# Kernel tuning notes

Measured on AMD Instinct MI355X. Metric: run time of the kernel, lower is better.

The kernel has to match this reference:

```python
import jax, jax.numpy as jnp
from jax import lax

D_MODEL = 1024
BATCH = 8
SEQ = 2048
DEPTH = 2
DEC_BATCH = 128
DEC_SEQ = 8
PAST_LEN = 16384

N_BRANCH = 4
W_BR = D_MODEL // 2
POOL_WINDOWS = (2, 4, 8, 16)
N_POOL_GROUPS = 4
POOL_GW = W_BR // N_POOL_GROUPS
POOL_PREV = max(POOL_WINDOWS) - 1
SCONV_K = 3
CCONV_K = 31
CHUNK = 128
N_SGU_GROUPS = 4
SGU_GW = W_BR // N_SGU_GROUPS
N_MEM = 256
N_XHEADS = 4
XHEAD_DIM = D_MODEL // N_XHEADS
D_FF = 4 * D_MODEL
EPS = 1e-6
SPLIT_POINTS = (W_BR, 2 * W_BR, 3 * W_BR, 4 * W_BR, 6 * W_BR, 8 * W_BR)
PROJ_W = 8 * W_BR + N_BRANCH * D_MODEL


def rmsnorm(x, g):
    xf = x.astype(jnp.float32)
    y = xf * lax.rsqrt(jnp.mean(xf * xf, axis=-1, keepdims=True) + EPS)
    return (y * g.astype(jnp.float32)).astype(x.dtype)


def layernorm(x, g, b):
    xf = x.astype(jnp.float32)
    xc = xf - jnp.mean(xf, axis=-1, keepdims=True)
    var = jnp.mean(xc * xc, axis=-1, keepdims=True)
    y = xc * lax.rsqrt(var + EPS) * g.astype(jnp.float32) + b.astype(jnp.float32)
    return y.astype(x.dtype)


def pool_mix(ext, pos0, pool_w, pool_scale):
    L = ext.shape[1] - POOL_PREV
    ef = ext.astype(jnp.float32)
    c = jnp.cumsum(ef, axis=1)
    c = jnp.concatenate([jnp.zeros_like(c[:, :1]), c], axis=1)
    pos = pos0 + jnp.arange(L)
    outs = []
    for g, w in enumerate(POOL_WINDOWS):
        sl = slice(g * POOL_GW, (g + 1) * POOL_GW)
        win_sum = c[:, POOL_PREV + 1:, sl] - c[:, POOL_PREV + 1 - w:POOL_PREV + 1 - w + L, sl]
        cnt = jnp.minimum(pos + 1, w).astype(jnp.float32)[None, :, None]
        p = win_sum / cnt - ef[:, POOL_PREV:, sl]
        outs.append(p.astype(pool_w.dtype) @ pool_w[g])
    return jnp.concatenate(outs, axis=-1) * pool_scale


def causal_dwconv(ext, w):
    C = ext.shape[-1]
    return lax.conv_general_dilated(ext, w[:, None, :].astype(ext.dtype), window_strides=(1,), padding='VALID',
                                    dimension_numbers=('NWC', 'WIO', 'NWC'), feature_group_count=C)


def chunk_spatial_mix(v, w_s, b_s):
    Bn, L, _ = v.shape
    Lp = -(-L // CHUNK) * CHUNK
    vp = jnp.pad(v, ((0, 0), (0, Lp - L), (0, 0))).reshape(Bn, Lp // CHUNK, CHUNK, N_SGU_GROUPS, SGU_GW)
    causal = jnp.tril(jnp.ones((CHUNK, CHUNK), dtype=bool))
    ws = jnp.where(causal[None], w_s, jnp.zeros_like(w_s))
    s = jnp.einsum('gts,bnsgc->bntgc', ws, vp) + jnp.transpose(b_s)[None, None, :, :, None]
    return s.reshape(Bn, Lp, W_BR)[:, :L]


def mixer_block(h, pool_prev, sconv_prev, cconv_prev, pos0, w_in, pool_w, pool_scale, sconv_w,
                sgu_ln_g, sgu_ln_b, sgu_w, sgu_b, cconv_w, cconv_b, cconv_ln_g, cconv_ln_b,
                w_branch, b_gate, w_mix_out):
    Bn, L, _ = h.shape
    z = h @ w_in
    a_u, b_h, b_b, b_c, c_uv, d_in, g_in = jnp.split(z, SPLIT_POINTS, axis=-1)
    pool_ext = jnp.concatenate([pool_prev, a_u], axis=1)
    a_out = pool_mix(pool_ext, pos0, pool_w, pool_scale)
    new_pool = pool_ext[:, -POOL_PREV:]
    sc_ext = jnp.concatenate([sconv_prev, b_c * b_h], axis=1)
    b_out = b_b * causal_dwconv(sc_ext, sconv_w)
    new_sconv = sc_ext[:, -(SCONV_K - 1):]
    c_u, c_v = jnp.split(jax.nn.gelu(c_uv), 2, axis=-1)
    c_vn = layernorm(c_v, sgu_ln_g, sgu_ln_b)
    c_out = c_u * chunk_spatial_mix(c_vn, sgu_w, sgu_b)
    d_a, d_b = jnp.split(d_in, 2, axis=-1)
    cc_ext = jnp.concatenate([cconv_prev, d_a * jax.nn.sigmoid(d_b)], axis=1)
    d_c = causal_dwconv(cc_ext, cconv_w) + cconv_b
    d_out = jax.nn.silu(layernorm(d_c, cconv_ln_g, cconv_ln_b))
    new_cconv = cc_ext[:, -(CCONV_K - 1):]
    branches = jnp.stack([a_out, b_out, c_out, d_out], axis=2)
    proj = jnp.einsum('blkw,kwd->blkd', branches, w_branch)
    gates = jax.nn.sigmoid(g_in.reshape(Bn, L, N_BRANCH, D_MODEL) + b_gate)
    merged = jnp.sum(gates * proj, axis=2)
    return merged @ w_mix_out, new_pool, new_sconv, new_cconv, c_vn


def mem_kv(mem, g, w_k, w_v):
    Bn = mem.shape[0]
    m = rmsnorm(mem, g)
    k = (m @ w_k).reshape(Bn, N_MEM, N_XHEADS, XHEAD_DIM)
    v = (m @ w_v).reshape(Bn, N_MEM, N_XHEADS, XHEAD_DIM)
    return k, v


def cross_attend(h, k, v, w_q, w_o):
    Bn, L, _ = h.shape
    q = (h @ w_q).reshape(Bn, L, N_XHEADS, XHEAD_DIM)
    s = jnp.einsum('blhd,bmhd->bhlm', q, k).astype(jnp.float32) * (XHEAD_DIM ** -0.5)
    p = jax.nn.softmax(s, axis=-1).astype(v.dtype)
    o = jnp.einsum('bhlm,bmhd->blhd', p, v).reshape(Bn, L, D_MODEL)
    return o @ w_o


def sq_relu_mlp(h, w1, w2):
    return jnp.square(jax.nn.relu(h @ w1)) @ w2


def run_trunk(x, pool_prev, sconv_prev, cconv_prev, mem_k, mem_v, pos0, P):
    pools, sconvs, cconvs, vs = [], [], [], []
    for l in range(DEPTH):
        h = rmsnorm(x, P['norm_mix_g'][l])
        m, npool, nsc, ncc, vn = mixer_block(
            h, pool_prev[l], sconv_prev[l], cconv_prev[l], pos0,
            P['w_in'][l], P['pool_w'][l], P['pool_scale'][l], P['sconv_w'][l],
            P['sgu_ln_g'][l], P['sgu_ln_b'][l], P['sgu_w'][l], P['sgu_b'][l],
            P['cconv_w'][l], P['cconv_b'][l], P['cconv_ln_g'][l], P['cconv_ln_b'][l],
            P['w_branch'][l], P['b_gate'][l], P['w_mix_out'][l])
        x = x + m
        x = x + cross_attend(rmsnorm(x, P['norm_x_g'][l]), mem_k[l], mem_v[l], P['w_xq'][l], P['w_xo'][l])
        x = x + sq_relu_mlp(rmsnorm(x, P['norm_ffn_g'][l]), P['w_ff1'][l], P['w_ff2'][l])
        pools.append(npool)
        sconvs.append(nsc)
        cconvs.append(ncc)
        vs.append(vn)
    return rmsnorm(x, P['norm_f_g']), pools, sconvs, cconvs, vs


def setup_inputs(seed: int = 0) -> dict:
    key = jax.random.key(seed)
    ks = iter(jax.random.split(key, 48))
    def nrm(shape, scale):
        return scale * jax.random.normal(next(ks), shape, jnp.float32)
    def gain(shape):
        return 1.0 + 0.05 * jax.random.normal(next(ks), shape, jnp.float32)
    dD = D_MODEL ** -0.5
    return {
        'x_prompt': nrm((BATCH, SEQ, D_MODEL), 1.0),
        'x_sample': nrm((DEC_BATCH, DEC_SEQ, D_MODEL), 1.0),
        'state_pool': nrm((DEPTH, DEC_BATCH, POOL_PREV, W_BR), 1.0),
        'state_sconv': nrm((DEPTH, DEC_BATCH, SCONV_K - 1, W_BR), 1.0),
        'state_cconv': nrm((DEPTH, DEC_BATCH, CCONV_K - 1, W_BR), 0.5),
        'cache_mem_k': nrm((DEPTH, DEC_BATCH, N_MEM, N_XHEADS, XHEAD_DIM), 1.0),
        'cache_mem_v': nrm((DEPTH, DEC_BATCH, N_MEM, N_XHEADS, XHEAD_DIM), 1.0),
        'mem_prompt': nrm((BATCH, N_MEM, D_MODEL), 1.0),
        'norm_mix_g': gain((DEPTH, D_MODEL)),
        'w_in': nrm((DEPTH, D_MODEL, PROJ_W), dD),
        'pool_w': nrm((DEPTH, N_POOL_GROUPS, POOL_GW, POOL_GW), POOL_GW ** -0.5),
        'pool_scale': 1.0 + 0.1 * jax.random.normal(next(ks), (DEPTH, W_BR), jnp.float32),
        'sconv_w': nrm((DEPTH, SCONV_K, W_BR), SCONV_K ** -0.5),
        'sgu_ln_g': gain((DEPTH, W_BR)),
        'sgu_ln_b': nrm((DEPTH, W_BR), 0.02),
        'sgu_w': nrm((DEPTH, N_SGU_GROUPS, CHUNK, CHUNK), CHUNK ** -0.5),
        'sgu_b': 1.0 + 0.02 * jax.random.normal(next(ks), (DEPTH, N_SGU_GROUPS, CHUNK), jnp.float32),
        'cconv_w': nrm((DEPTH, CCONV_K, W_BR), CCONV_K ** -0.5),
        'cconv_b': nrm((DEPTH, W_BR), 0.02),
        'cconv_ln_g': gain((DEPTH, W_BR)),
        'cconv_ln_b': nrm((DEPTH, W_BR), 0.02),
        'w_branch': nrm((DEPTH, N_BRANCH, W_BR, D_MODEL), W_BR ** -0.5),
        'b_gate': nrm((DEPTH, N_BRANCH, D_MODEL), 0.02),
        'w_mix_out': nrm((DEPTH, D_MODEL, D_MODEL), dD),
        'norm_x_g': gain((DEPTH, D_MODEL)),
        'norm_mem_g': gain((DEPTH, D_MODEL)),
        'w_xq': nrm((DEPTH, D_MODEL, D_MODEL), dD),
        'w_xk': nrm((DEPTH, D_MODEL, D_MODEL), dD),
        'w_xv': nrm((DEPTH, D_MODEL, D_MODEL), dD),
        'w_xo': nrm((DEPTH, D_MODEL, D_MODEL), dD),
        'norm_ffn_g': gain((DEPTH, D_MODEL)),
        'w_ff1': nrm((DEPTH, D_MODEL, D_FF), dD),
        'w_ff2': nrm((DEPTH, D_FF, D_MODEL), D_FF ** -0.5),
        'norm_f_g': gain((D_MODEL,)),
    }


def reference(x_prompt, x_sample, state_pool, state_sconv, state_cconv, cache_mem_k, cache_mem_v, mem_prompt,
              norm_mix_g, w_in, pool_w, pool_scale, sconv_w, sgu_ln_g, sgu_ln_b, sgu_w, sgu_b,
              cconv_w, cconv_b, cconv_ln_g, cconv_ln_b, w_branch, b_gate, w_mix_out,
              norm_x_g, norm_mem_g, w_xq, w_xk, w_xv, w_xo, norm_ffn_g, w_ff1, w_ff2, norm_f_g):
    P = {'norm_mix_g': norm_mix_g, 'w_in': w_in, 'pool_w': pool_w, 'pool_scale': pool_scale,
         'sconv_w': sconv_w, 'sgu_ln_g': sgu_ln_g, 'sgu_ln_b': sgu_ln_b, 'sgu_w': sgu_w, 'sgu_b': sgu_b,
         'cconv_w': cconv_w, 'cconv_b': cconv_b, 'cconv_ln_g': cconv_ln_g, 'cconv_ln_b': cconv_ln_b,
         'w_branch': w_branch, 'b_gate': b_gate, 'w_mix_out': w_mix_out, 'norm_x_g': norm_x_g,
         'w_xq': w_xq, 'w_xo': w_xo, 'norm_ffn_g': norm_ffn_g, 'w_ff1': w_ff1, 'w_ff2': w_ff2,
         'norm_f_g': norm_f_g}
    dt = x_prompt.dtype
    kv = [mem_kv(mem_prompt, norm_mem_g[l], w_xk[l], w_xv[l]) for l in range(DEPTH)]
    mem_k_prompt = jnp.stack([k for k, _ in kv])
    mem_v_prompt = jnp.stack([v for _, v in kv])
    zp = jnp.zeros((DEPTH, BATCH, POOL_PREV, W_BR), dt)
    zs = jnp.zeros((DEPTH, BATCH, SCONV_K - 1, W_BR), dt)
    zc = jnp.zeros((DEPTH, BATCH, CCONV_K - 1, W_BR), dt)
    y_prompt, pool_p, sconv_p, cconv_p, _ = run_trunk(x_prompt, zp, zs, zc, mem_k_prompt, mem_v_prompt, 0, P)
    y_sample, pool_s, sconv_s, cconv_s, v_s = run_trunk(x_sample, state_pool, state_sconv, state_cconv,
                                                        cache_mem_k, cache_mem_v, PAST_LEN, P)
    new_pool_prompt = jnp.stack(pool_p)
    new_sconv_prompt = jnp.stack(sconv_p)
    new_cconv_prompt = jnp.stack(cconv_p)
    new_pool_sample = jnp.stack(pool_s)
    new_sconv_sample = jnp.stack(sconv_s)
    new_cconv_sample = jnp.stack(cconv_s)
    sgu_v_sample = jnp.stack(v_s)
    return (y_prompt, y_sample, new_pool_prompt, new_sconv_prompt, new_cconv_prompt, mem_k_prompt, mem_v_prompt,
            new_pool_sample, new_sconv_sample, new_cconv_sample, sgu_v_sample)
```

## Files before the change

### kernel.hip

```cpp
#include <hip/hip_runtime.h>
#include <hip/hip_cooperative_groups.h>
#include <cstdio>
#include <cstdint>
namespace cg = cooperative_groups;
#ifndef PROBE_G
#define PROBE_G -1
#endif
#ifndef PROBE_C
#define PROBE_C 0
#endif
#ifndef PROBE_S
#define PROBE_S 0
#endif
#ifndef PROBE_A
#define PROBE_A 0
#endif
#ifndef PROBE_B
#define PROBE_B 0
#endif
#ifndef EN_SGU
#define EN_SGU 1
#endif
#ifndef EN_CP
#define EN_CP 1
// ... 733 lines not shown
                    if (r < RB) { hist = 15; col = 0; kk = r; } else if (r < RBB) { hist = 2; col = 512; kk = r - RB; } else if (r < RD) { hist = 0; col = 1024; kk = r - RBB; } else { hist = 30; col = 2560; kk = r - RD; }
                    const int t = tt0 - hist + kk;
                    if (t >= 0) vb[i] = *(const u32x4*)(Z + (size_t)(rowbase + t) * ZP + col + cc8);
                }
            }
#pragma unroll
            for (int i = 0; i < HB; ++i) {
                const int c = tid + 512 * (h * HB + i), r = c >> 6, cc8 = (c & 63) * 8;
                if (c < NR * 64) *(u32x4*)(tile + r * WBR + cc8) = vb[i];
            }
        }
    }
    __syncthreads();
    if (lastp) {
#pragma unroll 1
        for (int c = tid; c < NR * 64; c += 512) {
            const int r = c >> 6, cc8 = (c & 63) * 8;
            if (r < RBB || r >= RD) {
                int hist, kk, nc; size_t ob;
                if (r < RB) { hist = 15; kk = r; nc = 15; ob = O_POOLP + ((size_t)l * NB + b) * 15 * WBR; }
                else if (r < RBB) { hist = 2; kk = r - RB; nc = 2; ob = O_SCP + ((size_t)l * NB + b) * 2 * WBR; }
                else { hist = 30; kk = r - RD; nc = 30; ob = O_CCP + ((size_t)l * NB + b) * 30 * WBR; }
                const int ci = (tt0 - hist + kk) - (SEQ - nc);
                if (ci >= 0) { const u32x4 v = *(const u32x4*)(tile + r * WBR + cc8); float* o = out_of(p) + ob + (size_t)ci * WBR + cc8;
                    *(f32x4*)o = (f32x4){bf_lo(v.x), bf_hi(v.x), bf_lo(v.y), bf_hi(v.y)}; *(f32x4*)(o + 4) = (f32x4){bf_lo(v.z), bf_hi(v.z), bf_lo(v.w), bf_hi(v.w)}; }
            }
        }
    }
    float oA[NT], oB[NT];
    switch (wave >> 1) {
        case 0: pool_compute_h<2>(tile + RA * WBR, ch, tt0, oA); break;
        case 1: pool_compute_h<4>(tile + RA * WBR, ch, tt0, oA); break;
        case 2: pool_compute_h<8>(tile + RA * WBR, ch, tt0, oA); break;
        default: pool_compute_h<16>(tile + RA * WBR, ch, tt0, oA); break;
    }
    {
        const bf16_t* tb = tile + RB * WBR; const bf16_t* tbb = tile + RBB * WBR;
#pragma unroll
        for (int j = 0; j < NT; ++j) {
            const float c = cc.sw0 * ldh(tb, j * WBR + ch) + cc.sw1 * ldh(tb, (j + 1) * WBR + ch) + cc.sw2 * ldh(tb, (j + 2) * WBR + ch);
            oB[j] = ldh(tbb, j * WBR + ch) * c;
        }
    }
    float a[NT];
#pragma unroll
    for (int j = 0; j < NT; ++j) a[j] = cc.cb;
    {
        const bf16_t* td = tile + RD * WBR;
#pragma unroll
        for (int k = 0; k < NT + 30; ++k) {
            const float v = ldh(td, k * WBR + ch);
#pragma unroll
            for (int j = 0; j < NT; ++j) { const int tap = k - j; if (tap >= 0 && tap <= 30) a[j] += cc.cw[tap] * v; }
        }
    }
    {
        float v[2 * NT];
#pragma unroll
        for (int j = 0; j < NT; ++j) { v[2 * j] = a[j]; v[2 * j + 1] = a[j] * a[j]; }
        XReduce<2 * NT, 32>::run(v, lane);
        const int idx = lane >> 1;
        if ((lane & 1) == 0) red[((idx >> 1) * 8 + wave) * 2 + (idx & 1)] = v[0];
    }
    __syncthreads();
#pragma unroll
    for (int j = 0; j < NT; ++j) {
        const f32x4* rp = (const f32x4*)(red + j * 16); const f32x4 r0 = rp[0], r1 = rp[1], r2 = rp[2], r3 = rp[3];
        const float s1 = (r0[0] + r0[2]) + (r1[0] + r1[2]) + (r2[0] + r2[2]) + (r3[0] + r3[2]), s2 = (r0[1] + r0[3]) + (r1[1] + r1[3]) + (r2[1] + r2[3]) + (r3[1] + r3[3]);
        const float mean = s1 * (1.f / 512.f), var = fmaxf(s2 * (1.f / 512.f) - mean * mean, 0.f), rstd = __builtin_amdgcn_rsqf(var + EPS);
        const float y = (a[j] - mean) * rstd * cc.lng + cc.lnb;
        tile[(0 * NT + j) * WBR + ch] = (bf16_t)(pk_bf16(oA[j], 0.f) & 0xffffu);
        tile[(1 * NT + j) * WBR + ch] = (bf16_t)(pk_bf16(oB[j], 0.f) & 0xffffu);
        tile[(2 * NT + j) * WBR + ch] = (bf16_t)(pk_bf16(y * sigmoidf_(y), 0.f) & 0xffffu);
    }
    __syncthreads();
    {
        bf16_t* BRb = (bf16_t*)(ws_of(p) + WS_BR) + (size_t)row0 * 2048;
#pragma unroll
        for (int q = 0; q < 6; ++q) {
            const int idx = tid + 512 * q, br = idx >> 10, j = (idx >> 6) & 15, c8 = (idx & 63) * 8;
            const u32x4 v = *(const u32x4*)(tile + (br * NT + j) * WBR + c8);
            *(u32x4*)(BRb + (size_t)j * 2048 + (br == 2 ? 1536 : br * 512) + c8) = v;
        }
    }
    __syncthreads();
}

DI void sgu_item(const Params& p, int l, int it, unsigned char* lds) {
    const int tid = opaque_tid(), lane = tid & 63, wave = __builtin_amdgcn_readfirstlane(tid >> 6);
    const int g = it & 3, chunk = (it >> 2) & 15, b = it >> 6;
    const int rowbase = b * SEQ + chunk * 128;
    const bf16_t* Z = (const bf16_t*)(ws_of(p) + WS_Z);
    bf16_t* vnT = (bf16_t*)lds;
    float* Sb = (float*)(lds + 36864);
    {
        u32x4 v[16];
#pragma unroll
        for (int r = 0; r < 16; ++r) v[r] = *(const u32x4*)(Z + (size_t)(rowbase + wave * 16 + r) * ZP + 2048 + lane * 8);
        float s1[16], s2[16];
#pragma unroll
        for (int r = 0; r < 16; ++r) {
            const float x[8] = {bf_lo(v[r].x), bf_hi(v[r].x), bf_lo(v[r].y), bf_hi(v[r].y), bf_lo(v[r].z), bf_hi(v[r].z), bf_lo(v[r].w), bf_hi(v[r].w)};
            float a = 0.f, q = 0.f;
#pragma unroll
            for (int i = 0; i < 8; ++i) { a += x[i]; q += x[i] * x[i]; }
            s1[r] = a; s2[r] = q;
        }
        {
            float vv[32];
#pragma unroll
            for (int r = 0; r < 16; ++r) { vv[2 * r] = s1[r]; vv[2 * r + 1] = s2[r]; }
            XReduce<32, 32>::run(vv, lane);
            float* sb = (float*)(lds + LDS_MISC + 1024) + wave * 32;
            if ((lane & 1) == 0) sb[lane >> 1] = vv[0];
            asm volatile("s_waitcnt lgkmcnt(0)" ::: "memory");
#pragma unroll
            for (int r = 0; r < 16; ++r) { s1[r] = sb[2 * r]; s2[r] = sb[2 * r + 1]; }
            asm volatile("" ::: "memory");
        }
        if ((lane >> 4) == g) {
            const int c0 = (lane & 15) * 8;
            const f32x4 gA = *(const f32x4*)(p.in[13] + l * WBR + lane * 8), gB = *(const f32x4*)(p.in[13] + l * WBR + lane * 8 + 4);
            const f32x4 bA = *(const f32x4*)(p.in[14] + l * WBR + lane * 8), bB = *(const f32x4*)(p.in[14] + l * WBR + lane * 8 + 4);
            const float gg[8] = {gA.x, gA.y, gA.z, gA.w, gB.x, gB.y, gB.z, gB.w}, bb[8] = {bA.x, bA.y, bA.z, bA.w, bB.x, bB.y, bB.z, bB.w};
#pragma unroll
            for (int r = 0; r < 16; ++r) {
                const int s = wave * 16 + r;
                const float mean = s1[r] * (1.f / 512.f), var = fmaxf(s2[r] * (1.f / 512.f) - mean * mean, 0.f), rstd = __builtin_amdgcn_rsqf(var + EPS);
                const float x[8] = {bf_lo(v[r].x), bf_hi(v[r].x), bf_lo(v[r].y), bf_hi(v[r].y), bf_lo(v[r].z), bf_hi(v[r].z), bf_lo(v[r].w), bf_hi(v[r].w)};
#pragma unroll
                for (int i = 0; i < 8; ++i) { const float y = (x[i] - mean) * rstd * gg[i] + bb[i]; vnT[(c0 + i) * 136 + s] = (bf16_t)(pk_bf16(y, 0.f) & 0xffffu); }
            }
        }
    }
    __syncthreads();
    {
        const int fr = lane & 15, kq = lane >> 4;
        f32x4 acc[8];
#pragma unroll
        for (int cb = 0; cb < 8; ++cb) acc[cb] = (f32x4){0.f, 0.f, 0.f, 0.f};
        const bf16_t* Wt = (const bf16_t*)(ws_of(p) + WS_SGUW) + ((size_t)l * 4 + g) * 16384 + (size_t)(wave * 16 + fr) * 128 + kq * 8;
        const int nks = (wave >> 1) + 1;
        for (int ks = 0; ks < nks; ++ks) {
            const bf16x8 a = *(const bf16x8*)(Wt + ks * 32);
#pragma unroll
            for (int cb = 0; cb < 8; ++cb) {
                const bf16x8 bfr = *(const bf16x8*)(vnT + (cb * 16 + fr) * 136 + ks * 32 + kq * 8);
                acc[cb] = __builtin_amdgcn_mfma_f32_16x16x32_bf16(a, bfr, acc[cb], 0, 0, 0);
            }
        }
        const float* bs = p.in[16] + ((size_t)l * 4 + g) * 128;
#pragma unroll
        for (int j = 0; j < 4; ++j) {
            const int t = wave * 16 + kq * 4 + j; const float bt = bs[t];
#pragma unroll
            for (int cb = 0; cb < 8; ++cb) Sb[t * 132 + cb * 16 + fr] = acc[cb][j] + bt;
        }
    }
    __syncthreads();
    {
        bf16_t* BR2 = (bf16_t*)(ws_of(p) + WS_BR) + 1024 + g * 128;
        u32x4 cu[4];
#pragma unroll
        for (int q = 0; q < 4; ++q) { const int idx = tid + 512 * q, t = idx >> 4, c8 = (idx & 15) * 8; cu[q] = *(const u32x4*)(Z + (size_t)(rowbase + t) * ZP + 1536 + g * 128 + c8); }
#pragma unroll
        for (int q = 0; q < 4; ++q) {
            const int idx = tid + 512 * q, t = idx >> 4, c8 = (idx & 15) * 8;
            const f32x4 sa = *(const f32x4*)(Sb + t * 132 + c8), sb = *(const f32x4*)(Sb + t * 132 + c8 + 4); const u32x4 u = cu[q]; u32x4 w;
            w.x = pk_bf16(bf_lo(u.x) * sa[0], bf_hi(u.x) * sa[1]); w.y = pk_bf16(bf_lo(u.y) * sa[2], bf_hi(u.y) * sa[3]);
            w.z = pk_bf16(bf_lo(u.z) * sb[0], bf_hi(u.z) * sb[1]); w.w = pk_bf16(bf_lo(u.w) * sb[2], bf_hi(u.w) * sb[3]);
            *(u32x4*)(BR2 + (size_t)(rowbase + t) * 2048 + c8) = w;
        }
    }
    __syncthreads();
}

DI void branch_phase(const Params& p, int l, unsigned char* lds, int G, int mask) {
    const int tid = opaque_tid(), lane = tid & 63, wave = __builtin_amdgcn_readfirstlane(tid >> 6);
    float* red = (float*)(lds + LDS_MISC); float* tile = (float*)lds;
    if (mask & 1) {
        const int bid = opaque_bid();
        if (G == 256) {
            if (bid < 128) { if (EN_SGU) sgu_item(p, l, bid * 4, lds); }
            else for (int k = 0; k < 3; ++k) { if (EN_SGU) sgu_item(p, l, (bid - 128) * 4 + 1 + k, lds); }
        } else for (int it = bid; it < 512; it += G) { if (EN_SGU) sgu_item(p, l, it, lds); }
    }
    if (!(mask & 2)) return;
    ConvConst cc;
#pragma unroll
    for (int t = 0; t < 31; ++t) cc.cw[t] = p.in[17][((size_t)l * 31 + t) * WBR + tid];
    cc.cb = p.in[18][l * WBR + tid]; cc.lng = p.in[19][l * WBR + tid]; cc.lnb = p.in[20][l * WBR + tid];
    cc.sw0 = p.in[12][(size_t)l * 3 * WBR + tid]; cc.sw1 = p.in[12][(size_t)l * 3 * WBR + WBR + tid]; cc.sw2 = p.in[12][(size_t)l * 3 * WBR + 2 * WBR + tid];
    cc.sg = p.in[13][l * WBR + tid]; cc.sb = p.in[14][l * WBR + tid];
    if (G == 256) {
        const int bid = opaque_bid();
        for (int k = 0; k < 4; ++k) { const int it = bid * 4 + k; if (EN_CP) conv_item_p(p, l, it >> 7, (it & 127) * 16, cc, lds, red, tid, lane, wave); }
        if (bid < 128) { if (EN_CS) conv_item<8, true>(p, l, bid, 0, cc, tile, red, tid, lane, wave); }
    } else
    for (int it = opaque_bid(); it < 1152; it += G) {
        if (it < 1024) { if (EN_CP) conv_item_p(p, l, it >> 7, (it & 127) * 16, cc, lds, red, tid, lane, wave); }
        else { if (EN_CS) conv_item<8, true>(p, l, it - 1024, 0, cc, tile, red, tid, lane, wave); }
    }
}

constexpr int KPITCH = 264;
DI void attn_prompt_unit(const Params& p, int l, int u, unsigned char* lds) {
    const int tid = opaque_tid(), lane = tid & 63, wave = tid >> 6, fr = lane & 15, kq = lane >> 4;
    const int b = u >> 6, h = (u >> 4) & 3, qb = u & 15;
    const size_t hb = ((size_t)(l * 8 + b) * 4 + h) * 65536;
    const bf16_t* Kg = (const bf16_t*)(ws_of(p) + WS_KP) + hb; const bf16_t* Vg = (const bf16_t*)(ws_of(p) + WS_VTP) + hb;
    bf16_t* img = (bf16_t*)lds;
    const int qrow = b * SEQ + qb * 128 + wave * 16 + fr;
    const bf16_t* Qg = (const bf16_t*)(ws_of(p) + WS_Q) + (size_t)qrow * DM + h * 256 + kq * 8;
    bf16x8 qf[8];
#pragma unroll
    for (int ks = 0; ks < 8; ++ks) qf[ks] = *(const bf16x8*)(Qg + ks * 32);
    {
        u32x4 st[16];
#pragma unroll
        for (int i = 0; i < 16; ++i) { const int c = tid + 512 * i, r = c >> 5, c16 = c & 31; st[i] = *(const u32x4*)(Kg + r * 256 + c16 * 8); }
#pragma unroll
        for (int i = 0; i < 16; ++i) { const int c = tid + 512 * i, r = c >> 5, c16 = c & 31; *(u32x4*)(img + r * KPITCH + c16 * 8) = st[i]; }
    }
    __syncthreads();
    f32x4 s[16];
#pragma unroll
    for (int kb = 0; kb < 16; kb += 2) {
        bf16x8 kf0[8], kf1[8];
#pragma unroll
        for (int ks = 0; ks < 8; ++ks) { kf0[ks] = *(const bf16x8*)(img + (kb * 16 + fr) * KPITCH + ks * 32 + kq * 8); kf1[ks] = *(const bf16x8*)(img + ((kb + 1) * 16 + fr) * KPITCH + ks * 32 + kq * 8); }
        s[kb] = (f32x4){0.f, 0.f, 0.f, 0.f}; s[kb + 1] = (f32x4){0.f, 0.f, 0.f, 0.f};
#pragma unroll
        for (int ks = 0; ks < 8; ++ks) {
            s[kb] = __builtin_amdgcn_mfma_f32_16x16x32_bf16(kf0[ks], qf[ks], s[kb], 0, 0, 0);
            s[kb + 1] = __builtin_amdgcn_mfma_f32_16x16x32_bf16(kf1[ks], qf[ks], s[kb + 1], 0, 0, 0);
        }
    }
    u32x4 vst[16];
#pragma unroll
    for (int i = 0; i < 16; ++i) { const int c = tid + 512 * i, r = c >> 5, c16 = c & 31; vst[i] = *(const u32x4*)(Vg + r * 256 + c16 * 8); }
    float mx = -INFINITY;
#pragma unroll
    for (int kb = 0; kb < 16; ++kb) mx = fmaxf(fmaxf(fmaxf(mx, s[kb][0]), fmaxf(s[kb][1], s[kb][2])), s[kb][3]);
    mx = fmaxf(mx, __shfl_xor(mx, 16)); mx = fmaxf(mx, __shfl_xor(mx, 32));
    float sum = 0.f;
#pragma unroll
    for (int kb = 0; kb < 16; ++kb)
#pragma unroll
        for (int j = 0; j < 4; ++j) { const float e = __builtin_amdgcn_exp2f(s[kb][j] - mx); s[kb][j] = e; sum += e; }
    sum += __shfl_xor(sum, 16); sum += __shfl_xor(sum, 32);
    const float inv = __builtin_amdgcn_rcpf(sum);
    bf16x8 pb[8];
#pragma unroll
    for (int k2 = 0; k2 < 8; ++k2) {
        u32x4 w; w.x = pk_bf16(s[2 * k2][0], s[2 * k2][1]); w.y = pk_bf16(s[2 * k2][2], s[2 * k2][3]); w.z = pk_bf16(s[2 * k2 + 1][0], s[2 * k2 + 1][1]); w.w = pk_bf16(s[2 * k2 + 1][2], s[2 * k2 + 1][3]);
        pb[k2] = __builtin_bit_cast(bf16x8, w);
    }
    __syncthreads();
#pragma unroll
    for (int i = 0; i < 16; ++i) { const int c = tid + 512 * i, r = c >> 5, c16 = c & 31; *(u32x4*)(img + r * KPITCH + c16 * 8) = vst[i]; }
    __syncthreads();
    bf16_t* Og = (bf16_t*)(ws_of(p) + WS_O) + (size_t)qrow * DM + h * 256 + kq * 4;
#pragma unroll 2
    for (int db = 0; db < 16; db += 2) {
        f32x4 o0 = (f32x4){0.f, 0.f, 0.f, 0.f}, o1 = (f32x4){0.f, 0.f, 0.f, 0.f};
        bf16x8 vf0[8], vf1[8];
#pragma unroll
        for (int k2 = 0; k2 < 8; ++k2) {
            const bf16_t* vp = img + (db * 16 + fr) * KPITCH + k2 * 32 + kq * 4;
            const s16x4 lo = *(const s16x4*)vp, hi = *(const s16x4*)(vp + 16), lo1 = *(const s16x4*)(vp + 16 * KPITCH), hi1 = *(const s16x4*)(vp + 16 * KPITCH + 16);
            vf0[k2] = (bf16x8){lo[0], lo[1], lo[2], lo[3], hi[0], hi[1], hi[2], hi[3]};
            vf1[k2] = (bf16x8){lo1[0], lo1[1], lo1[2], lo1[3], hi1[0], hi1[1], hi1[2], hi1[3]};
        }
#pragma unroll
        for (int k2 = 0; k2 < 8; ++k2) {
            o0 = __builtin_amdgcn_mfma_f32_16x16x32_bf16(vf0[k2], pb[k2], o0, 0, 0, 0);
            o1 = __builtin_amdgcn_mfma_f32_16x16x32_bf16(vf1[k2], pb[k2], o1, 0, 0, 0);
        }
        u32x2 w; w.x = pk_bf16(o0[0] * inv, o0[1] * inv); w.y = pk_bf16(o0[2] * inv, o0[3] * inv);
        *(u32x2*)(Og + db * 16) = w;
        w.x = pk_bf16(o1[0] * inv, o1[1] * inv); w.y = pk_bf16(o1[2] * inv, o1[3] * inv);
        *(u32x2*)(Og + db * 16 + 16) = w;
    }
    __syncthreads();
}

DI void attn_sample_item(const Params& p, int l, int it, unsigned char* lds) {
    const int tid = opaque_tid(), lane = tid & 63, wave = tid >> 6, fr = lane & 15, kq = lane >> 4;
    const int b = it >> 2, h = it & 3;
    const float* Kc = p.in[5] + (((size_t)l * NSB + b) * 256) * 1024 + h * 256;
    const float* Vc = p.in[6] + (((size_t)l * NSB + b) * 256) * 1024 + h * 256;
    float* sS = (float*)lds;
    float* red = (float*)(lds + 8192);
    const int qrow = MP + b * NSQ + (fr & 7);
    const bf16_t* Qg = (const bf16_t*)(ws_of(p) + WS_Q) + (size_t)qrow * DM + h * 256 + kq * 8;
    bf16x8 qf[8];
#pragma unroll
    for (int ks = 0; ks < 8; ++ks) { qf[ks] = *(const bf16x8*)(Qg + ks * 32); if (fr >= 8) qf[ks] = (bf16x8){0, 0, 0, 0, 0, 0, 0, 0}; }
#pragma unroll
    for (int kb = 0; kb < 2; ++kb) {
        const float* kp = Kc + (size_t)(wave * 32 + kb * 16 + fr) * 1024 + kq * 8;
        f32x4 ka[8], kbv[8];
#pragma unroll
        for (int ks = 0; ks < 8; ++ks) { ka[ks] = __builtin_nontemporal_load((const f32x4*)(kp + ks * 32)); kbv[ks] = __builtin_nontemporal_load((const f32x4*)(kp + ks * 32 + 4)); }
        f32x4 s = (f32x4){0.f, 0.f, 0.f, 0.f};
#pragma unroll
        for (int ks = 0; ks < 8; ++ks) {
            u32x4 w; w.x = pk_bf16(ka[ks][0], ka[ks][1]); w.y = pk_bf16(ka[ks][2], ka[ks][3]); w.z = pk_bf16(kbv[ks][0], kbv[ks][1]); w.w = pk_bf16(kbv[ks][2], kbv[ks][3]);
            s = __builtin_amdgcn_mfma_f32_16x16x32_bf16(__builtin_bit_cast(bf16x8, w), qf[ks], s, 0, 0, 0);
        }
        if (fr < 8) {
#pragma unroll
            for (int j = 0; j < 4; ++j) sS[(wave * 32 + kb * 16 + kq * 4 + j) * 8 + fr] = s[j];
        }
    }
    __syncthreads();
    {
        float v[4]; float mx = -INFINITY;
#pragma unroll
        for (int i = 0; i < 4; ++i) { v[i] = sS[(lane + 64 * i) * 8 + wave]; mx = fmaxf(mx, v[i]); }
        mx = wave_max(mx); float sum = 0.f;
#pragma unroll
        for (int i = 0; i < 4; ++i) { v[i] = __builtin_amdgcn_exp2f(v[i] - mx); sum += v[i]; }
        sum = wave_sum(sum); const float inv = 1.f / sum;
#pragma unroll
        for (int i = 0; i < 4; ++i) sS[(lane + 64 * i) * 8 + wave] = v[i] * inv;
    }
    __syncthreads();
    {
        f32x4 o[8];
#pragma unroll
        for (int q = 0; q < 8; ++q) o[q] = (f32x4){0.f, 0.f, 0.f, 0.f};
        const float* vp = Vc + (size_t)(wave * 32) * 1024 + lane * 4;
#pragma unroll 8
        for (int k = 0; k < 32; ++k) {
            const f32x4 v = __builtin_nontemporal_load((const f32x4*)(vp + (size_t)k * 1024));
            const f32x4 p0 = *(const f32x4*)(sS + (wave * 32 + k) * 8), p1 = *(const f32x4*)(sS + (wave * 32 + k) * 8 + 4);
            o[0] += v * p0[0]; o[1] += v * p0[1]; o[2] += v * p0[2]; o[3] += v * p0[3];
            o[4] += v * p1[0]; o[5] += v * p1[1]; o[6] += v * p1[2]; o[7] += v * p1[3];
        }
#pragma unroll
        for (int q = 0; q < 8; ++q) *(f32x4*)(red + ((wave * 8 + q) * 256) + lane * 4) = o[q];
    }
    __syncthreads();
    {
        const int q = tid >> 6; f32x4 a = (f32x4){0.f, 0.f, 0.f, 0.f};
#pragma unroll
        for (int w = 0; w < 8; ++w) a += *(const f32x4*)(red + ((w * 8 + q) * 256) + lane * 4);
        bf16_t* Og = (bf16_t*)(ws_of(p) + WS_O) + (size_t)(MP + b * NSQ + q) * DM + h * 256 + lane * 4;
        u32x2 w; w.x = pk_bf16(a[0], a[1]); w.y = pk_bf16(a[2], a[3]); *(u32x2*)Og = w;
    }
    __syncthreads();
}

DI void attn_phase(const Params& p, int l, unsigned char* lds, int G, int mask) {
    for (int it = opaque_bid(); it < 1024; it += G) {
        if (it < 512) {
            int u = it;
            if (G == 256) { const int c = it & 255; u = (it & 256) + (c & 7) * 32 + (c >> 3); }
            if (mask & 1) attn_prompt_unit(p, l, u, lds);
        } else { if (mask & 2) attn_sample_item(p, l, it - 512, lds); }
    }
}

DI void final_phase(const Params& p, int G) {
    const int tid = opaque_tid(), lane = tid & 63, wave = tid >> 6;
    const bf16_t* XBf = (const bf16_t*)(ws_of(p) + WS_XB); const float* SS = (const float*)(ws_of(p) + WS_SS); const float* g = p.in[33];
    f32x4 gv[4];
#pragma unroll
    for (int j = 0; j < 4; ++j) gv[j] = ((const f32x4*)g)[lane + 64 * j];
    const int NW = G * 8;
    for (int m0 = opaque_bid() * 8 + wave; m0 < MT; m0 += 4 * NW) {
        u32x2 xv[4][4]; float sv[4];
#pragma unroll
        for (int r = 0; r < 4; ++r) {
            const int m = m0 + r * NW; const bool ok = m < MT; const int mm = ok ? m : m0;
            sv[r] = (lane < 16) ? SS[(size_t)mm * 16 + lane] : 0.f;
            const u32x2* xr = (const u32x2*)(XBf + (size_t)mm * DM) + lane;
#pragma unroll
            for (int j = 0; j < 4; ++j) xv[r][j] = xr[64 * j];
        }
#pragma unroll
        for (int r = 0; r < 4; ++r) {
            const int m = m0 + r * NW; if (m >= MT) break;
            const float rs = __builtin_amdgcn_rsqf(wave_sum(sv[r]) * (1.f / 1024.f) + EPS);
            f32x4* o = (f32x4*)(out_of(p) + (size_t)m * DM) + lane;
#pragma unroll
            for (int j = 0; j < 4; ++j) { const u32x2 v = xv[r][j]; o[64 * j] = (f32x4){bf_lo(v.x), bf_hi(v.x), bf_lo(v.y), bf_hi(v.y)} * rs * gv[j]; }
        }
    }
}

constexpr int MPITCH = 264, MOPB = 64 * MPITCH * 2;
DI void mini_unit(const Params& p, unsigned char* lds, int kind, const bf16_t* A, const bf16_t* Bt, int Kfull, int mu, int nct, float scale, const float* xin_s) {
    const int tid = opaque_tid(), lane = tid & 63, wave = __builtin_amdgcn_readfirstlane(tid >> 6), fr = lane & 15, kq = lane >> 4, rb = wave & 3, kh = wave >> 2;
    const int rt = mu / nct, ct = mu % nct, r0 = rt * 64 + rb * 16;
    unsigned char* ws = ws_of(p);
    f32x4 tot[4], acc[4];
#pragma unroll
    for (int cb = 0; cb < 4; ++cb) { tot[cb] = (f32x4){0.f, 0.f, 0.f, 0.f}; acc[cb] = (f32x4){0.f, 0.f, 0.f, 0.f}; }
    const int pitch = Kfull, nch = Kfull >> 8;
    const bf16_t* Ag = A + (size_t)(rt * 64 + (tid >> 5)) * pitch + (tid & 31) * 8;
    const bf16_t* Bg = Bt + (size_t)(ct * 64 + (tid >> 5)) * pitch + (tid & 31) * 8;
    const int sto = (tid >> 5) * MPITCH + (tid & 31) * 8;
    u32x4 ra[4], rbv[4];
#pragma unroll
    for (int i = 0; i < 4; ++i) { ra[i] = *(const u32x4*)(Ag + (size_t)(16 * i) * pitch); rbv[i] = *(const u32x4*)(Bg + (size_t)(16 * i) * pitch); }
    __syncthreads();
    {
        bf16_t* sa = (bf16_t*)lds; bf16_t* sb = (bf16_t*)(lds + MOPB);
#pragma unroll
        for (int i = 0; i < 4; ++i) { *(u32x4*)(sa + sto + 16 * i * MPITCH) = ra[i]; *(u32x4*)(sb + sto + 16 * i * MPITCH) = rbv[i]; }
    }
    __syncthreads();
    for (int c = 0; c < nch; ++c) {
        const bool more = (c + 1 < nch);
        if (more) {
#pragma unroll
            for (int i = 0; i < 4; ++i) { ra[i] = *(const u32x4*)(Ag + (size_t)(16 * i) * pitch + (c + 1) * 256); rbv[i] = *(const u32x4*)(Bg + (size_t)(16 * i) * pitch + (c + 1) * 256); }
        }
        const bf16_t* sa = (const bf16_t*)(lds + (c & 1) * 2 * MOPB) + (rb * 16 + fr) * MPITCH + kh * 128 + kq * 8;
        const bf16_t* sb = (const bf16_t*)(lds + (c & 1) * 2 * MOPB + MOPB) + fr * MPITCH + kh * 128 + kq * 8;
#pragma unroll
        for (int ks = 0; ks < 4; ++ks) {
            const bf16x8 a = *(const bf16x8*)(sa + ks * 32);
#pragma unroll
            for (int cb = 0; cb < 4; ++cb) { const bf16x8 bfr = *(const bf16x8*)(sb + cb * 16 * MPITCH + ks * 32); acc[cb] = __builtin_amdgcn_mfma_f32_16x16x32_bf16(bfr, a, acc[cb], 0, 0, 0); }
        }
        if (kind == 9) {
            if (c & 1) {
                const int sg = c >> 1;
                const bf16_t* gp = (const bf16_t*)(ws + WS_Z) + (size_t)(MP + r0 + fr) * ZP + 3072 + 1024 * sg + ct * 64 + 4 * kq;
#pragma unroll
                for (int cb = 0; cb < 4; ++cb) { const u32x2 g = *(const u32x2*)(gp + cb * 16);
                    tot[cb][0] += bf_lo(g.x) * acc[cb][0]; tot[cb][1] += bf_hi(g.x) * acc[cb][1]; tot[cb][2] += bf_lo(g.y) * acc[cb][2]; tot[cb][3] += bf_hi(g.y) * acc[cb][3];
                    acc[cb] = (f32x4){0.f, 0.f, 0.f, 0.f}; }
            }
        }
        if (more) {
            bf16_t* sa2 = (bf16_t*)(lds + ((c + 1) & 1) * 2 * MOPB); bf16_t* sb2 = (bf16_t*)(lds + ((c + 1) & 1) * 2 * MOPB + MOPB);
#pragma unroll
            for (int i = 0; i < 4; ++i) { *(u32x4*)(sa2 + sto + 16 * i * MPITCH) = ra[i]; *(u32x4*)(sb2 + sto + 16 * i * MPITCH) = rbv[i]; }
        }
        __syncthreads();
    }
    if (kind != 9) {
#pragma unroll
        for (int cb = 0; cb < 4; ++cb) tot[cb] = acc[cb];
    }
    float* red = (float*)lds;
    if (kh == 1) {
#pragma unroll
        for (int cb = 0; cb < 4; ++cb) *(f32x4*)(red + ((rb * 64 + lane) * 4 + cb) * 4) = tot[cb];
    }
    __syncthreads();
    if (kh == 0) {
#pragma unroll
        for (int cb = 0; cb < 4; ++cb) tot[cb] += *(const f32x4*)(red + ((rb * 64 + lane) * 4 + cb) * 4);
        const int row = MP + r0 + fr, col0 = ct * 64 + 4 * kq;
        if (kind == 8) {
            bf16_t* XB = (bf16_t*)(ws + WS_XB) + (size_t)row * DM + col0; const float* xi = xin_s ? xin_s + (size_t)(r0 + fr) * DM + col0 : nullptr;
            float ss = 0.f;
#pragma unroll
            for (int cb = 0; cb < 4; ++cb) {
                f32x4 x;
                if (xin_s) x = *(const f32x4*)(xi + cb * 16); else { const u32x2 v = *(const u32x2*)(XB + cb * 16); x = (f32x4){bf_lo(v.x), bf_hi(v.x), bf_lo(v.y), bf_hi(v.y)}; }
                x += tot[cb];
                u32x2 w; w.x = pk_bf16(x[0], x[1]); w.y = pk_bf16(x[2], x[3]); *(u32x2*)(XB + cb * 16) = w;
                const f32x4 y = (f32x4){bf_lo(w.x), bf_hi(w.x), bf_lo(w.y), bf_hi(w.y)};
                ss += (y[0] * y[0] + y[1] * y[1]) + (y[2] * y[2] + y[3] * y[3]);
            }
            ss += __shfl_xor(ss, 16); ss += __shfl_xor(ss, 32);
            if (kq == 0) ((float*)(ws + WS_SS))[(size_t)row * 16 + ct] = ss;
        } else if (kind == 0 || kind == 7) {
            const f32x4 s4 = *(const f32x4*)((const float*)(ws + WS_SS) + (size_t)row * 16 + kq * 4);
            float t = (s4[0] + s4[1]) + (s4[2] + s4[3]); t += __shfl_xor(t, 16); t += __shfl_xor(t, 32);
            const float r = __builtin_amdgcn_rsqf(t * (1.f / 1024.f) + EPS) * scale;
            bf16_t* Q = (kind == 0) ? (bf16_t*)(ws + WS_Q) + (size_t)row * DM + col0 : (bf16_t*)(ws + WS_Z) + (size_t)row * DFF + col0;
#pragma unroll
            for (int cb = 0; cb < 4; ++cb) {
                f32x4 v = tot[cb] * r;
                if (kind == 7) { v[0] = fmaxf(v[0], 0.f); v[1] = fmaxf(v[1], 0.f); v[2] = fmaxf(v[2], 0.f); v[3] = fmaxf(v[3], 0.f); v = v * v; }
                u32x2 w; w.x = pk_bf16(v[0], v[1]); w.y = pk_bf16(v[2], v[3]); *(u32x2*)(Q + cb * 16) = w; }
        } else {
            bf16_t* MG = (bf16_t*)(ws + WS_MG) + (size_t)row * DM + col0;
#pragma unroll
            for (int cb = 0; cb < 4; ++cb) { u32x2 w; w.x = pk_bf16(tot[cb][0], tot[cb][1]); w.y = pk_bf16(tot[cb][2], tot[cb][3]); *(u32x2*)(MG + cb * 16) = w; }
        }
    }
    __syncthreads();
}

#define XB_TMO      128
#define XB_XCNT(j)  (256  + 64 * (j))
#define XB_XSUB(j)  (1280 + 64 * (j))
#define XB_XGEN(j)  (2304 + 64 * (j))
#define XB_TOP      3328
#define XB_TOPGEN   3392
#define XCD_BAR_WORDS 3456
#define XB_SPIN_CAP (1u << 22)
DI unsigned xb_ld(unsigned* p)              { return __hip_atomic_load(p, __ATOMIC_RELAXED, __HIP_MEMORY_SCOPE_AGENT); }
DI unsigned xb_add(unsigned* p, unsigned v) { return __hip_atomic_fetch_add(p, v, __ATOMIC_RELAXED, __HIP_MEMORY_SCOPE_AGENT); }
DI unsigned xb_xcc_id() { return (unsigned)__builtin_amdgcn_s_getreg((3 << 11) | 20) & 0xFu; }
#define XB_SPIN(cond, bar) do { unsigned _sp = 0; while (cond) { __builtin_amdgcn_s_sleep(1); \
    if ((++_sp & 255u) == 0u) { if (xb_ld(&(bar)[XB_TMO])) break; if (_sp > XB_SPIN_CAP) { atomicAdd(&(bar)[XB_TMO], 1u); break; } } } } while (0)
struct XcdBarrier { unsigned* bar; unsigned x; volatile LAS unsigned* st; };
DI XcdBarrier xcd_barrier_post(unsigned* bar, volatile LAS unsigned* st) {
    XcdBarrier b; b.bar = bar; b.x = xb_xcc_id(); b.st = st;
    if (threadIdx.x == 0) (void)xb_add(&bar[XB_XCNT(b.x)], 1u);
    return b;
}
DI void xcd_barrier_complete(unsigned* bar, unsigned x, unsigned& nloc, unsigned& nx) {
    const unsigned G = gridDim.x * gridDim.y * gridDim.z;
    unsigned sum, cnt, mine, sp = 0u;
    for (;;) {
        sum = 0u; cnt = 0u; mine = 0u;
#pragma unroll
        for (unsigned j = 0; j < 16; ++j) { const unsigned c = xb_ld(&bar[XB_XCNT(j)]); sum += c; cnt += (c > 0u) ? 1u : 0u; mine = (j == x) ? c : mine; }
        if (sum == G) break;
        __builtin_amdgcn_s_sleep(1);
        if ((++sp & 255u) == 0u) { if (xb_ld(&bar[XB_TMO])) break; if (sp > XB_SPIN_CAP) { atomicAdd(&bar[XB_TMO], 1u); break; } }
    }
    nloc = mine > 0u ? mine : 1u; nx = cnt > 0u ? cnt : 1u;
}
DI void xcd_barrier(const XcdBarrier& b) {
    asm volatile("s_waitcnt vmcnt(0)" ::: "memory");
    __syncthreads();
    if (threadIdx.x == 0) {
        unsigned* bar = b.bar;
        __builtin_amdgcn_s_waitcnt(0);
        unsigned nloc = b.st[0], nx = b.st[1];
        if (nloc == 0u) { xcd_barrier_complete(bar, b.x, nloc, nx); b.st[0] = nloc; b.st[1] = nx; }
        const unsigned old = xb_add(&bar[XB_XSUB(b.x)], 1u);
        const unsigned gen = old / nloc;
        if (old + 1u == (gen + 1u) * nloc) {
            __builtin_amdgcn_fence(__ATOMIC_RELEASE, "agent");
            asm volatile("s_waitcnt vmcnt(0)" ::: "memory");
            const unsigned og = xb_add(&bar[XB_TOP], 1u);
            const unsigned tg = og / nx;
            if (og + 1u == (tg + 1u) * nx) xb_add(&bar[XB_TOPGEN], 1u);
            else XB_SPIN(xb_ld(&bar[XB_TOPGEN]) == tg, bar);
            __builtin_amdgcn_fence(__ATOMIC_ACQUIRE, "agent");
            xb_add(&bar[XB_XGEN(b.x)], 1u);
            asm volatile("s_waitcnt vmcnt(0)" ::: "memory");
        } else {
            XB_SPIN(xb_ld(&bar[XB_XGEN(b.x)]) == gen, bar);
            __builtin_amdgcn_fence(__ATOMIC_ACQUIRE, "agent");
            asm volatile("s_waitcnt vmcnt(0)" ::: "memory");
        }
    }
    __syncthreads();
}

__global__ void __launch_bounds__(512, 2) fwd_megakernel(Params p) {
    extern __shared__ __attribute__((aligned(16))) unsigned char lds[];
    cg::grid_group grid = cg::this_grid();
    const int G = gridDim.x;
    volatile LAS int* dsc = (volatile LAS int*)((LAS unsigned char*)lds + LDS_MISC + 2048);
    volatile LAS unsigned* bst = (volatile LAS unsigned*)((LAS unsigned char*)lds + LDS_MISC + 4096);
    if (threadIdx.x < 2) bst[threadIdx.x] = 0u;
    __syncthreads();
    const bool multi = (p.ph_hi - p.ph_lo) > 1;
    XcdBarrier xbar; xbar.bar = (unsigned*)(p.ws + WS_CTL); xbar.x = 0; xbar.st = bst;
    if (multi) xbar = xcd_barrier_post((unsigned*)(p.ws + WS_CTL), bst);
    for (int ph = p.ph_lo; ph < p.ph_hi; ++ph) {
        int is_gemm = 0, K = 1024;
        if (ph == 0) { int reps = PROBE_A ? 2 : 1; asm volatile("" : "+s"(reps)); for (int r = 0; r < reps; ++r) { if (EN_PRO) prologue(p, lds, G, r == 0 ? 7 : PROBE_A); __syncthreads(); } }
        else if (ph == NPH - 1) final_phase(p, G);
        else {
            const int l = (ph - 1) / 9, s = (ph - 1) % 9;
            if (s == 1) { int reps = PROBE_B ? 2 : 1; asm volatile("" : "+s"(reps)); for (int r = 0; r < reps; ++r) { if (EN_BR) branch_phase(p, l, lds, G, r == 0 ? 3 : PROBE_B); __syncthreads(); } }
            else if (s == 5) { int reps = PROBE_C ? 2 : 1; asm volatile("" : "+s"(reps)); for (int r = 0; r < reps; ++r) { if (EN_AT) attn_phase(p, l, lds, G, r == 0 ? 3 : PROBE_C); __syncthreads(); } }
            else {
                is_gemm = 1; K = (s == 2) ? 2048 : (s == 8) ? 4096 : 1024;
                if (threadIdx.x == 0) {
                    const float* X = (const float*)(ws_of(p) + WS_X);
                    int mode = 1, nN = 4, kind = 0, nkv = 0, ldz = 0; float scale = 1.f;
                    const void *A = nullptr, *B = nullptr, *xin_p = X, *xin_s = X + (size_t)MP * DM, *bias = nullptr, *Zout = nullptr;
                    switch (s) {
                        case 0: mode = 0; A = ws_of(p) + WS_XB; B = ws_of(p) + WS_WIN + (size_t)l * 16 * MiB; nkv = (l == 0) ? 128 : 0; Zout = ws_of(p) + WS_Z; ldz = ZP; bias = p.in[22] + (size_t)l * 4096; break;
                        case 2: mode = 2; A = ws_of(p) + WS_BR; B = ws_of(p) + WS_WB + (size_t)l * 4 * MiB; break;
                        case 3: kind = 8; A = ws_of(p) + WS_MG; B = ws_of(p) + WS_WMIX + (size_t)l * 2 * MiB; if (l == 0) { xin_p = p.in[0]; xin_s = p.in[1]; } break;
                        case 4: kind = 0; A = ws_of(p) + WS_XB; B = ws_of(p) + WS_WQ + (size_t)l * 2 * MiB; Zout = ws_of(p) + WS_Q; ldz = DM; scale = 0.0625f * LOG2E; break;
                        case 6: kind = 8; A = ws_of(p) + WS_O; B = ws_of(p) + WS_WO + (size_t)l * 2 * MiB; break;
                        case 7: kind = 7; nN = 16; A = ws_of(p) + WS_XB; B = ws_of(p) + WS_W1 + (size_t)l * 8 * MiB; Zout = ws_of(p) + WS_Z; ldz = DFF; break;
                        default: kind = 8; A = ws_of(p) + WS_Z; B = ws_of(p) + WS_W2 + (size_t)l * 8 * MiB; break;
                    }
                    dsc[0] = mode; dsc[1] = nN; dsc[2] = K; dsc[3] = kind; dsc[4] = nkv; dsc[5] = ldz; dsc[6] = __float_as_int(scale); dsc[7] = (s == 3 && l == 0) ? 1 : 0;
                    const unsigned long long pa[8] = {(unsigned long long)A, (unsigned long long)B, (unsigned long long)(ws_of(p) + WS_MB), (unsigned long long)(ws_of(p) + WS_WKV), (unsigned long long)xin_p, (unsigned long long)xin_s, (unsigned long long)bias, (unsigned long long)Zout};
#pragma unroll
                    for (int i = 0; i < 8; ++i) { dsc[8 + 2 * i] = (int)(unsigned)pa[i]; dsc[9 + 2 * i] = (int)(unsigned)(pa[i] >> 32); }
                }
                __syncthreads();
            }
        }
        int greps = 1; if (PROBE_G >= 0 && is_gemm && ((ph - 1) % 9) == PROBE_G) greps = 2; asm volatile("" : "+s"(greps));
        for (int gr = 0; gr < greps; ++gr)
        if (EN_GEMM && is_gemm) {
            pg8::SchedU S; S.d = (pg8::DescP)dsc; S.G = G; S.c = opaque_bid();
            pg8::EpiU E; E.d = (pg8::DescP)dsc; E.ws = ws_of(p); E.out = out_of(p);
            pg8::gemm_phase((LAS unsigned char*)lds, K, (ph - 1) % 9 == 2, S, E);
            const int l = (ph - 1) / 9, s = (ph - 1) % 9;
            if (s == 2 || s == 3 || s == 4 || s == 6 || s == 7 || s == 8) {
                unsigned char* ws = ws_of(p);
                int kind = 8; const bf16_t* A; const bf16_t* B; float scale = 1.f;
                const float* xin_s = (l == 0 && s == 3) ? p.in[1] : nullptr;
                if (s == 2) { kind = 9; A = (const bf16_t*)(ws + WS_BR) + (size_t)MP * 2048; B = (const bf16_t*)(ws + WS_WB + (size_t)l * 4 * MiB); }
                else if (s == 3) { A = (const bf16_t*)(ws + WS_MG) + (size_t)MP * DM; B = (const bf16_t*)(ws + WS_WMIX + (size_t)l * 2 * MiB); }
                else if (s == 4) { kind = 0; A = (const bf16_t*)(ws + WS_XB) + (size_t)MP * DM; B = (const bf16_t*)(ws + WS_WQ + (size_t)l * 2 * MiB); scale = 0.0625f * LOG2E; }
                else if (s == 6) { A = (const bf16_t*)(ws + WS_O) + (size_t)MP * DM; B = (const bf16_t*)(ws + WS_WO + (size_t)l * 2 * MiB); }
                else if (s == 7) { kind = 7; A = (const bf16_t*)(ws + WS_XB) + (size_t)MP * DM; B = (const bf16_t*)(ws + WS_W1 + (size_t)l * 8 * MiB); }
                else { A = (const bf16_t*)(ws + WS_Z) + (size_t)MP * DFF; B = (const bf16_t*)(ws + WS_W2 + (size_t)l * 8 * MiB); }
                const int nct = (s == 7) ? 64 : 16;
                for (int mu = opaque_bid(); mu < 16 * nct; mu += G) mini_unit(p, lds, kind, A, B, K, mu, nct, scale, xin_s);
            }
        }
        if (ph + 1 < p.ph_hi) {
            if (p.ph_lo < 0) grid.sync();
            else { int reps = 1 + PROBE_S; asm volatile("" : "+s"(reps)); for (int r = 0; r < reps; ++r) xcd_barrier(xbar); }
        }
    }
}

#ifndef MK_PER_PHASE
#define MK_PER_PHASE 0
#endif
extern "C" void kernel_launch(void* const* d_in, const int* in_sizes, int n_in, void* d_out, int out_size, void* d_ws, size_t ws_size, hipStream_t stream) {
    static int grid = 0;
    if (grid == 0) {
        if (n_in != 34 || out_size != (int)O_END || ws_size < WS_END) { fprintf(stderr, "kernel_launch: unexpected shapes: n_in %d out %d ws %zu\n", n_in, out_size, ws_size); grid = -1; return; }
        int dev = 0, cus = 0, per_cu = 0;
        (void)hipGetDevice(&dev); (void)hipDeviceGetAttribute(&cus, hipDeviceAttributeMultiprocessorCount, dev);
        if (hipFuncSetAttribute((const void*)fwd_megakernel, hipFuncAttributeMaxDynamicSharedMemorySize, LDS_BYTES) != hipSuccess) { fprintf(stderr, "kernel_launch: hipFuncSetAttribute failed\n"); grid = -1; return; }
        if (hipOccupancyMaxActiveBlocksPerMultiprocessor(&per_cu, (const void*)fwd_megakernel, 512, LDS_BYTES) != hipSuccess || per_cu < 1) { fprintf(stderr, "kernel_launch: occupancy query gave %d\n", per_cu); per_cu = 1; }
        (void)hipGetLastError();
        grid = cus * per_cu; if (grid > 256) grid = 256;
        if (grid <= 0) grid = 256;
    }
    if (grid < 0) return;
    Params p{};
    for (int i = 0; i < 34; ++i) p.in[i] = (const float*)d_in[i];
    p.out = (float*)d_out; p.ws = (unsigned char*)d_ws;
#if MK_PER_PHASE
    for (int ph = 0; ph < NPH; ++ph) { p.ph_lo = ph; p.ph_hi = ph + 1; hipLaunchKernelGGL(fwd_megakernel, dim3(grid), dim3(512), LDS_BYTES, stream, p); }
#else
    p.ph_lo = 0; p.ph_hi = NPH;
    (void)hipMemsetAsync((char*)d_ws + WS_CTL, 0, 65536, stream);
    void* args[] = {&p};
    hipError_t e = hipLaunchCooperativeKernel((const void*)fwd_megakernel, dim3(grid), dim3(512), args, LDS_BYTES, stream);
    if (e != hipSuccess) fprintf(stderr, "kernel_launch: cooperative launch failed: %s (grid %d)\n", hipGetErrorString(e), grid);
#endif
}
```

Baseline: 2.291 ms.

## Pack two sample cross-attention items per block and drop nontemporal K/V loads

Sample-group cross-attention now handles two (batch, head) items per workgroup, with four waves per item each covering 64 keys, where before eight waves split one item 32 keys each. This halves the number of sample work units and runs them in a separate loop after the prompt attention units. The final reduction now writes 16-byte bf16 stores. K/V reads switch from nontemporal loads to ordinary cached loads. The aim is to cut per-item overhead and barrier count, at the cost of longer serial loops per wave and a changed balance between prompt and sample work.

```diff
diff --git a/kernel.hip b/kernel.hip
--- a/kernel.hip
+++ b/kernel.hip
@@ -1059,7 +1059,7 @@
         const float* kp = Kc + (size_t)(wave * 32 + kb * 16 + fr) * 1024 + kq * 8;
         f32x4 ka[8], kbv[8];
 #pragma unroll
-        for (int ks = 0; ks < 8; ++ks) { ka[ks] = __builtin_nontemporal_load((const f32x4*)(kp + ks * 32)); kbv[ks] = __builtin_nontemporal_load((const f32x4*)(kp + ks * 32 + 4)); }
+        for (int ks = 0; ks < 8; ++ks) { ka[ks] = *(const f32x4*)(kp + ks * 32); kbv[ks] = *(const f32x4*)(kp + ks * 32 + 4); }
         f32x4 s = (f32x4){0.f, 0.f, 0.f, 0.f};
 #pragma unroll
         for (int ks = 0; ks < 8; ++ks) {
@@ -1091,7 +1091,7 @@
         const float* vp = Vc + (size_t)(wave * 32) * 1024 + lane * 4;
 #pragma unroll 8
         for (int k = 0; k < 32; ++k) {
-            const f32x4 v = __builtin_nontemporal_load((const f32x4*)(vp + (size_t)k * 1024));
+            const f32x4 v = *(const f32x4*)(vp + (size_t)k * 1024);
             const f32x4 p0 = *(const f32x4*)(sS + (wave * 32 + k) * 8), p1 = *(const f32x4*)(sS + (wave * 32 + k) * 8 + 4);
             o[0] += v * p0[0]; o[1] += v * p0[1]; o[2] += v * p0[2]; o[3] += v * p0[3];
             o[4] += v * p1[0]; o[5] += v * p1[1]; o[6] += v * p1[2]; o[7] += v * p1[3];
@@ -1110,14 +1110,87 @@
     __syncthreads();
 }
 
+DI void attn_sample_pair(const Params& p, int l, int pr, unsigned char* lds) {
+    const int tid = opaque_tid(), lane = tid & 63, wave = tid >> 6, fr = lane & 15, kq = lane >> 4, sub = wave >> 2, w4 = wave & 3;
+    const int it = pr * 2 + sub, b = it >> 2, h = it & 3;
+    const float* Kc = p.in[5] + (((size_t)l * NSB + b) * 256) * 1024 + h * 256;
+    const float* Vc = p.in[6] + (((size_t)l * NSB + b) * 256) * 1024 + h * 256;
+    float* sS = (float*)lds + sub * 2048;
+    float* red = (float*)(lds + 16384) + sub * 8192;
+    const int qrow = MP + b * NSQ + (fr & 7);
+    const bf16_t* Qg = (const bf16_t*)(ws_of(p) + WS_Q) + (size_t)qrow * DM + h * 256 + kq * 8;
+    bf16x8 qf[8];
+#pragma unroll
+    for (int ks = 0; ks < 8; ++ks) { qf[ks] = *(const bf16x8*)(Qg + ks * 32); if (fr >= 8) qf[ks] = (bf16x8){0, 0, 0, 0, 0, 0, 0, 0}; }
+#pragma unroll 1
+    for (int kh2 = 0; kh2 < 2; ++kh2) {
+#pragma unroll
+        for (int kb = 0; kb < 2; ++kb) {
+            const int key0 = w4 * 64 + kh2 * 32 + kb * 16;
+            const float* kp = Kc + (size_t)(key0 + fr) * 1024 + kq * 8;
+            f32x4 ka[8], kbv[8];
+#pragma unroll
+            for (int ks = 0; ks < 8; ++ks) { ka[ks] = *(const f32x4*)(kp + ks * 32); kbv[ks] = *(const f32x4*)(kp + ks * 32 + 4); }
+            f32x4 s = (f32x4){0.f, 0.f, 0.f, 0.f};
+#pragma unroll
+            for (int ks = 0; ks < 8; ++ks) {
+                u32x4 w; w.x = pk_bf16(ka[ks][0], ka[ks][1]); w.y = pk_bf16(ka[ks][2], ka[ks][3]); w.z = pk_bf16(kbv[ks][0], kbv[ks][1]); w.w = pk_bf16(kbv[ks][2], kbv[ks][3]);
+                s = __builtin_amdgcn_mfma_f32_16x16x32_bf16(__builtin_bit_cast(bf16x8, w), qf[ks], s, 0, 0, 0);
+            }
+            if (fr < 8) {
+#pragma unroll
+                for (int j = 0; j < 4; ++j) sS[(key0 + kq * 4 + j) * 8 + fr] = s[j];
+            }
+        }
+    }
+    __syncthreads();
+#pragma unroll
+    for (int qq = 0; qq < 2; ++qq) {
+        const int q = w4 * 2 + qq;
+        float v[4]; float mx = -INFINITY;
+#pragma unroll
+        for (int i = 0; i < 4; ++i) { v[i] = sS[(lane + 64 * i) * 8 + q]; mx = fmaxf(mx, v[i]); }
+        mx = wave_max(mx); float sum = 0.f;
+#pragma unroll
+        for (int i = 0; i < 4; ++i) { v[i] = __builtin_amdgcn_exp2f(v[i] - mx); sum += v[i]; }
+        sum = wave_sum(sum); const float inv = 1.f / sum;
+#pragma unroll
+        for (int i = 0; i < 4; ++i) sS[(lane + 64 * i) * 8 + q] = v[i] * inv;
+    }
+    __syncthreads();
+    {
+        f32x4 o[8];
+#pragma unroll
+        for (int q = 0; q < 8; ++q) o[q] = (f32x4){0.f, 0.f, 0.f, 0.f};
+        const float* vp = Vc + (size_t)(w4 * 64) * 1024 + lane * 4;
+#pragma unroll 8
+        for (int k = 0; k < 64; ++k) {
+            const f32x4 v = *(const f32x4*)(vp + (size_t)k * 1024);
+            const f32x4 p0 = *(const f32x4*)(sS + (w4 * 64 + k) * 8), p1 = *(const f32x4*)(sS + (w4 * 64 + k) * 8 + 4);
+            o[0] += v * p0[0]; o[1] += v * p0[1]; o[2] += v * p0[2]; o[3] += v * p0[3];
+            o[4] += v * p1[0]; o[5] += v * p1[1]; o[6] += v * p1[2]; o[7] += v * p1[3];
+        }
+#pragma unroll
+        for (int q = 0; q < 8; ++q) *(f32x4*)(red + ((w4 * 8 + q) * 256) + lane * 4) = o[q];
+    }
+    __syncthreads();
+    {
+        const int q = (tid >> 5) & 7, d0 = (tid & 31) * 8; f32x4 a0 = (f32x4){0.f, 0.f, 0.f, 0.f}, a1 = a0;
+#pragma unroll
+        for (int w = 0; w < 4; ++w) { a0 += *(const f32x4*)(red + ((w * 8 + q) * 256) + d0); a1 += *(const f32x4*)(red + ((w * 8 + q) * 256) + d0 + 4); }
+        bf16_t* Og = (bf16_t*)(ws_of(p) + WS_O) + (size_t)(MP + b * NSQ + q) * DM + h * 256 + d0;
+        u32x4 w; w.x = pk_bf16(a0[0], a0[1]); w.y = pk_bf16(a0[2], a0[3]); w.z = pk_bf16(a1[0], a1[1]); w.w = pk_bf16(a1[2], a1[3]); *(u32x4*)Og = w;
+    }
+    __syncthreads();
+}
+
 DI void attn_phase(const Params& p, int l, unsigned char* lds, int G, int mask) {
-    for (int it = opaque_bid(); it < 1024; it += G) {
-        if (it < 512) {
-            int u = it;
-            if (G == 256) { const int c = it & 255; u = (it & 256) + (c & 7) * 32 + (c >> 3); }
-            if (mask & 1) attn_prompt_unit(p, l, u, lds);
-        } else { if (mask & 2) attn_sample_item(p, l, it - 512, lds); }
-    }
+    for (int it = opaque_bid(); it < 512; it += G) {
+        int u = it;
+        if (G == 256) { const int c = it & 255; u = (it & 256) + (c & 7) * 32 + (c >> 3); }
+        if (mask & 1) attn_prompt_unit(p, l, u, lds);
+    }
+    if (mask & 2) for (int pr = opaque_bid(); pr < 256; pr += G) attn_sample_pair(p, l, pr, lds);
 }
 
 DI void final_phase(const Params& p, int G) {
```

Result: no change. 2.282 ms (-0.4%).
